# Kernel optimization log

Hardware: AMD Instinct MI355X
Metric: run time of the kernel (lower is better)

Reference implementation:

```python
"""Hybrid diffusion / flow-matching backbone: DEPTH layers of a parallel-branch trunk, run for
(i) a context pass over x_prompt and (ii) one denoising step over x_sample, sharing all weights.

Per layer (sandwich RMSNorm + adaLN modulation on both sub-layers):
  h   = RMSNorm_pre(x) * (1 + scale1) + shift1            (c for latents, learned c_ctx for context)
  one combined input projection h @ w_in -> [q | k | v | fourier | u,v | gate_a | gate_f | gate_c]
  A: 2-D neighbourhood attention (8 heads x 128): latent query -> min(8,ROWS) x 16 clamped grid
     window of latent keys + ALL context keys in one softmax, learned per-head 2-D relative bias
     on the window; context query -> all context keys (no position)
  B: Fourier mixing (4 channel groups x 128): Re(2-D DFT over (positions, group channels))
  C: chunked spatial gating (4 groups x 128): u * (W_s RMSNorm(v) + b) in chunks of 128 positions
  merge: sum_i sigmoid(gate_i) * (branch_i @ w_br_i)  (D_MODEL wide), then @ w_out
  x  += gate1 * RMSNorm_post(mixer)
  x  += gate2 * RMSNorm_post(squared-ReLU MLP(RMSNorm_pre(x) * (1 + scale2) + shift2))

Inputs:
  x_prompt (BATCH, SEQ, D_MODEL)               context tokens of new requests
  x_sample (DEC_BATCH, DEC_SEQ, D_MODEL)       noisy latent tokens (grid DEC_SEQ//GRID_W x GRID_W)
  cache_k, cache_v (DEC_BATCH, DEPTH, PAST_LEN, N_HEADS_A, HEAD_DIM)  cached context keys / values
  c (DEC_BATCH, D_MODEL), c_ctx (D_MODEL,)     conditioning vectors
  weights stacked with leading DEPTH dim
Output tuple:
  y_prompt    (BATCH, SEQ, D_MODEL)
  y_sample    (DEC_BATCH, DEC_SEQ, D_MODEL)
  new_cache_k (BATCH, DEPTH, SEQ, N_HEADS_A, HEAD_DIM)
  new_cache_v (BATCH, DEPTH, SEQ, N_HEADS_A, HEAD_DIM)
"""
import math, functools
import jax, jax.numpy as jnp
from jax import lax

D_MODEL = 2048
BATCH = 32
SEQ = 256
DEPTH = 4
DEC_BATCH = 2
DEC_SEQ = 1024
PAST_LEN = 512

GRID_W = 64
HEAD_DIM = 128
N_HEADS_A = 8
W_A = N_HEADS_A * HEAD_DIM
GROUP_DIM = 128
N_GROUPS_F = 4
W_F = N_GROUPS_F * GROUP_DIM
N_GROUPS_C = 4
W_C = N_GROUPS_C * GROUP_DIM
CHUNK = 128
MAX_WIN_R = 8
WIN_C = 16
QBLK = 128
D_FF = 4 * D_MODEL
N_MOD = 6
IN_WIDTH = 3 * W_A + W_F + 2 * W_C + 3 * D_MODEL
RMS_EPS = 1e-6


def _rmsnorm(x, g):
    x32 = x.astype(jnp.float32)
    y = x32 * lax.rsqrt(jnp.mean(x32 * x32, axis=-1, keepdims=True) + RMS_EPS)
    return (y * g.astype(jnp.float32)).astype(x.dtype)


def _context_attention(q, k, v):
    B, S, H, hd = q.shape
    scale = 1.0 / math.sqrt(hd)
    qb = q.reshape(B, S // QBLK, QBLK, H, hd).transpose(1, 0, 2, 3, 4)

    def one_block(qi):
        s = jnp.einsum('bqhd,bkhd->bhqk', qi, k).astype(jnp.float32) * scale
        p = jax.nn.softmax(s, axis=-1).astype(v.dtype)
        return jnp.einsum('bhqk,bkhd->bqhd', p, v)

    o = lax.map(one_block, qb)
    return o.transpose(1, 0, 2, 3, 4).reshape(B, S, H * hd)


def _neighbourhood_attention(q, k, v, ck, cv, rpb):
    B, N, H, hd = q.shape
    rows = N // GRID_W
    win_r = min(MAX_WIN_R, rows)
    scale = 1.0 / math.sqrt(hd)
    r = jnp.arange(rows)
    r_start = jnp.clip(r - win_r // 2, 0, rows - win_r)
    row_idx = r_start[:, None] + jnp.arange(win_r)[None, :]
    qc = jnp.arange(GRID_W)
    c_start = jnp.clip(qc - WIN_C // 2, 0, GRID_W - WIN_C)
    kc = jnp.arange(GRID_W)
    col_valid = (kc[None, :] >= c_start[:, None]) & (kc[None, :] < c_start[:, None] + WIN_C)
    dr = row_idx - r[:, None] + (MAX_WIN_R - 1)
    dc = jnp.clip(kc[None, :] - qc[:, None], -(WIN_C - 1), WIN_C - 1) + (WIN_C - 1)
    bias = rpb[:, dr[:, None, :, None], dc[None, :, None, :]]
    bias = bias.transpose(1, 2, 0, 3, 4).astype(jnp.float32)

    qg = q.reshape(B, rows, GRID_W, H, hd)
    kg = k.reshape(B, rows, GRID_W, H, hd)
    vg = v.reshape(B, rows, GRID_W, H, hd)
    k_rows = kg[:, row_idx]
    v_rows = vg[:, row_idx]

    s_lat = jnp.einsum('brqhd,brikhd->brqhik', qg, k_rows).astype(jnp.float32) * scale + bias[None]
    s_lat = jnp.where(col_valid[None, None, :, None, None, :], s_lat, -jnp.inf)
    s_ctx = jnp.einsum('brqhd,blhd->brqhl', qg, ck).astype(jnp.float32) * scale
    n_lat = win_r * GRID_W
    s = jnp.concatenate([s_lat.reshape(B, rows, GRID_W, H, n_lat), s_ctx], axis=-1)
    p = jax.nn.softmax(s, axis=-1).astype(v.dtype)
    p_lat = p[..., :n_lat].reshape(B, rows, GRID_W, H, win_r, GRID_W)
    p_ctx = p[..., n_lat:]
    o = (jnp.einsum('brqhik,brikhd->brqhd', p_lat, v_rows)
         + jnp.einsum('brqhl,blhd->brqhd', p_ctx, cv))
    return o.reshape(B, N, H * hd)


def _fourier_mix(f):
    B, N, _ = f.shape
    fg = f.reshape(B, N, N_GROUPS_F, GROUP_DIM).astype(jnp.float32)
    y = jnp.fft.fft2(fg, axes=(1, 3), norm='ortho').real
    return y.astype(f.dtype).reshape(B, N, W_F)


def _spatial_gating(uv, g_sgu, w_sp, b_sp):
    B, N, _ = uv.shape
    uv = jax.nn.gelu(uv, approximate=False)
    u, v = jnp.split(uv, 2, axis=-1)
    v = _rmsnorm(v.reshape(B, N, N_GROUPS_C, GROUP_DIM), g_sgu)
    vc = v.reshape(B, N // CHUNK, CHUNK, N_GROUPS_C, GROUP_DIM)
    s = jnp.einsum('gpq,bcqgd->bcpgd', w_sp, vc) + b_sp.T[:, :, None]
    return u * s.reshape(B, N, W_C)


def _layer(x, mod, attend, w_in, w_br_a, w_br_f, w_br_c, w_out, g_sgu, w_sp, b_sp,
           g_pre_mix, g_post_mix, g_pre_mlp, g_post_mlp, w1, w2):
    sh1, sc1, gt1, sh2, sc2, gt2 = jnp.split(mod, N_MOD, axis=-1)
    B, N, _ = x.shape
    h = _rmsnorm(x, g_pre_mix) * (1.0 + sc1) + sh1
    proj = h @ w_in
    splits = (W_A, 2 * W_A, 3 * W_A, 3 * W_A + W_F, 3 * W_A + W_F + 2 * W_C,
              3 * W_A + W_F + 2 * W_C + D_MODEL, 3 * W_A + W_F + 2 * W_C + 2 * D_MODEL)
    q, k, v, f, uv, ga, gf, gc = jnp.split(proj, splits, axis=-1)
    q = q.reshape(B, N, N_HEADS_A, HEAD_DIM)
    k = k.reshape(B, N, N_HEADS_A, HEAD_DIM)
    v = v.reshape(B, N, N_HEADS_A, HEAD_DIM)
    o_a = attend(q, k, v)
    o_f = _fourier_mix(f)
    o_c = _spatial_gating(uv, g_sgu, w_sp, b_sp)
    merged = (jax.nn.sigmoid(ga) * (o_a @ w_br_a)
              + jax.nn.sigmoid(gf) * (o_f @ w_br_f)
              + jax.nn.sigmoid(gc) * (o_c @ w_br_c))
    x = x + gt1 * _rmsnorm(merged @ w_out, g_post_mix)
    h = _rmsnorm(x, g_pre_mlp) * (1.0 + sc2) + sh2
    ff = jnp.square(jax.nn.relu(h @ w1)) @ w2
    x = x + gt2 * _rmsnorm(ff, g_post_mlp)
    return x, k, v


def setup_inputs(seed: int = 0) -> dict:
    key = jax.random.key(seed)
    ks = jax.random.split(key, 32)

    def nrm(k, shape, scale):
        return jax.random.normal(k, shape, jnp.float32) * scale

    def gain(k, shape):
        return 1.0 + 0.02 * jax.random.normal(k, shape, jnp.float32)

    return {
        "x_prompt": nrm(ks[0], (BATCH, SEQ, D_MODEL), 1.0),
        "x_sample": nrm(ks[1], (DEC_BATCH, DEC_SEQ, D_MODEL), 1.0),
        "cache_k": nrm(ks[2], (DEC_BATCH, DEPTH, PAST_LEN, N_HEADS_A, HEAD_DIM), 1.0),
        "cache_v": nrm(ks[3], (DEC_BATCH, DEPTH, PAST_LEN, N_HEADS_A, HEAD_DIM), 1.0),
        "c": nrm(ks[4], (DEC_BATCH, D_MODEL), 1.0),
        "c_ctx": nrm(ks[5], (D_MODEL,), 1.0),
        "w_ada": nrm(ks[6], (DEPTH, D_MODEL, N_MOD * D_MODEL), 0.5 * D_MODEL ** -0.5),
        "b_ada": nrm(ks[7], (DEPTH, N_MOD * D_MODEL), 0.02),
        "g_pre_mix": gain(ks[8], (DEPTH, D_MODEL)),
        "g_post_mix": gain(ks[9], (DEPTH, D_MODEL)),
        "g_pre_mlp": gain(ks[10], (DEPTH, D_MODEL)),
        "g_post_mlp": gain(ks[11], (DEPTH, D_MODEL)),
        "w_in": nrm(ks[12], (DEPTH, D_MODEL, IN_WIDTH), D_MODEL ** -0.5),
        "rpb": nrm(ks[13], (DEPTH, N_HEADS_A, 2 * MAX_WIN_R - 1, 2 * WIN_C - 1), 0.5),
        "g_sgu": gain(ks[14], (DEPTH, N_GROUPS_C, GROUP_DIM)),
        "w_spatial": nrm(ks[15], (DEPTH, N_GROUPS_C, CHUNK, CHUNK), CHUNK ** -0.5),
        "b_spatial": gain(ks[16], (DEPTH, N_GROUPS_C, CHUNK)),
        "w_br_a": nrm(ks[17], (DEPTH, W_A, D_MODEL), W_A ** -0.5),
        "w_br_f": nrm(ks[18], (DEPTH, W_F, D_MODEL), W_F ** -0.5),
        "w_br_c": nrm(ks[19], (DEPTH, W_C, D_MODEL), W_C ** -0.5),
        "w_out": nrm(ks[20], (DEPTH, D_MODEL, D_MODEL), D_MODEL ** -0.5),
        "w_mlp1": nrm(ks[21], (DEPTH, D_MODEL, D_FF), D_MODEL ** -0.5),
        "w_mlp2": nrm(ks[22], (DEPTH, D_FF, D_MODEL), D_FF ** -0.5),
    }


def reference(x_prompt, x_sample, cache_k, cache_v, c, c_ctx, w_ada, b_ada,
              g_pre_mix, g_post_mix, g_pre_mlp, g_post_mlp, w_in, rpb, g_sgu,
              w_spatial, b_spatial, w_br_a, w_br_f, w_br_c, w_out, w_mlp1, w_mlp2):
    y_p = x_prompt
    y_s = x_sample
    silu_ctx = jax.nn.silu(c_ctx)
    silu_c = jax.nn.silu(c)
    new_k, new_v = [], []
    for l in range(DEPTH):
        shared = (w_in[l], w_br_a[l], w_br_f[l], w_br_c[l], w_out[l], g_sgu[l],
                  w_spatial[l], b_spatial[l], g_pre_mix[l], g_post_mix[l],
                  g_pre_mlp[l], g_post_mlp[l], w_mlp1[l], w_mlp2[l])
        mod_ctx = silu_ctx @ w_ada[l] + b_ada[l]
        mod_lat = (silu_c @ w_ada[l] + b_ada[l])[:, None, :]
        y_p, k_l, v_l = _layer(y_p, mod_ctx, _context_attention, *shared)
        new_k.append(k_l)
        new_v.append(v_l)
        attend_lat = functools.partial(_neighbourhood_attention, ck=cache_k[:, l],
                                       cv=cache_v[:, l], rpb=rpb[l])
        y_s, _, _ = _layer(y_s, mod_lat, attend_lat, *shared)
    new_cache_k = jnp.stack(new_k, axis=1)
    new_cache_v = jnp.stack(new_v, axis=1)
    return (y_p, y_s, new_cache_k, new_cache_v)
```

## Files before the change

### kernel.hip

```cpp
#include <hip/hip_runtime.h>
#include <cstdio>
#include <cstdint>

#ifndef MK_PER_PHASE
#define MK_PER_PHASE 0
#endif

#define LAS __attribute__((address_space(3)))
#define GAS __attribute__((address_space(1)))
typedef unsigned short bf16_t;
typedef short bf16x8 __attribute__((ext_vector_type(8)));
typedef short s16x4 __attribute__((ext_vector_type(4)));
typedef float f32x2 __attribute__((ext_vector_type(2)));
typedef float f32x4 __attribute__((ext_vector_type(4)));
typedef float f32x16 __attribute__((ext_vector_type(16)));
typedef unsigned u32x2 __attribute__((ext_vector_type(2)));
typedef unsigned u32x4 __attribute__((ext_vector_type(4)));

constexpr int D = 2048, M_CTX = 8192, M_LAT = 2048, M = M_CTX + M_LAT, DEPTH = 4;
constexpr int IN_W = 10752, D_FF = 8192, P2W = 7680;
constexpr int P2_F = 0, P2_U = 512, P2_V = 1024, P2_GA = 1536, P2_GF = 3584, P2_GC = 5632;
constexpr int OB_A = 0, OB_F = 1024, OB_C = 1536;
constexpr float RMS_EPS = 1e-6f;
constexpr size_t OUT_YS = (size_t)M_CTX * D, OUT_CK = (size_t)M * D, OUT_CV = OUT_CK + (size_t)32 * 4 * 256 * 1024;

constexpr size_t MiB = 1u << 20;
constexpr size_t WS_CTL = 0, CTL_BYTES = MiB;
constexpr size_t SZ_WIN = (size_t)IN_W * D * 2, SZ_WSQ = (size_t)D * D * 2, SZ_W1 = (size_t)D_FF * D * 2;
constexpr size_t WS_WIN = CTL_BYTES;
constexpr size_t WS_WBR = WS_WIN + 4 * SZ_WIN;
constexpr size_t WS_WOUT = WS_WBR + 4 * SZ_WSQ;
constexpr size_t WS_W1 = WS_WOUT + 4 * SZ_WSQ;
constexpr size_t WS_W2 = WS_W1 + 4 * SZ_W1;
constexpr size_t WS_TW256 = WS_W2 + 4 * SZ_W1;
constexpr size_t WS_TW1024 = WS_TW256 + 256 * 512 * 2;
constexpr size_t WS_WF = WS_TW1024 + 1024 * 2048 * 2;
constexpr size_t WS_WSP = WS_WF + 1024 * 512 * 2;
constexpr size_t WS_CK = WS_WSP + 4 * 4 * 128 * 128 * 2;
constexpr size_t WS_CV = WS_CK + (size_t)2 * 4 * 512 * 1024 * 2;
constexpr size_t WS_MOD = WS_CV + (size_t)2 * 4 * 512 * 1024 * 2;
constexpr size_t WS_H = ((WS_MOD + 4 * 3 * 12288 * 4) + 4095) & ~(size_t)4095;
constexpr size_t WS_QKV = WS_H + (size_t)M * D * 2;
constexpr size_t WS_P2 = WS_QKV + (size_t)3 * M * 1024 * 2;
constexpr size_t WS_FF1 = WS_QKV;
constexpr size_t WS_TT = WS_P2 + (size_t)M * P2W * 2;
constexpr size_t WS_TTL = WS_TT + (size_t)32 * 4 * 128 * 512 * 2;
constexpr size_t WS_OBR = WS_TT + (size_t)M * 1024 * 2;
constexpr size_t WS_MRG = WS_OBR + (size_t)M * D * 2;
constexpr size_t WS_SLAB = WS_MRG + (size_t)M * D * 2;
constexpr size_t WS_MIXB = WS_SLAB + (size_t)4 * M_LAT * D * 4;
constexpr size_t WS_END = WS_MIXB + (size_t)M_CTX * D * 2;
static_assert((size_t)M * D_FF * 2 <= (size_t)3 * M * 1024 * 2 + (size_t)M * P2W * 2, "FF1 overlay fits");
constexpr int CW_BAR = 4096;

constexpr int RING_BYTES = 131072, MISC_OFF = RING_BYTES + 320, LDS_BYTES = 147456;

#define LDS_WAIT() asm volatile("s_waitcnt lgkmcnt(0)" ::: "memory")
#define VM_WAIT() asm volatile("s_waitcnt vmcnt(0)" ::: "memory")

__device__ __forceinline__ unsigned cvt_pk_bf16(float lo, float hi) { unsigned r; asm volatile("v_cvt_pk_bf16_f32 %0, %1, %2" : "=v"(r) : "v"(lo), "v"(hi)); return r; }
__device__ __forceinline__ float bf2f(unsigned short h) { return __uint_as_float((unsigned)h << 16); }
__device__ __forceinline__ float bflo(unsigned w) { return __uint_as_float(w << 16); }
__device__ __forceinline__ float bfhi(unsigned w) { return __uint_as_float(w & 0xffff0000u); }
__device__ __forceinline__ float shx(float v, int o, int lane) { return __int_as_float(__builtin_amdgcn_ds_bpermute((lane ^ o) << 2, __float_as_int(v))); }
__device__ __forceinline__ float wave_sum(float v, int lane) {
#pragma unroll
    for (int o = 1; o < 64; o <<= 1) v += shx(v, o, lane);
    return v;
}

namespace pg8 {
constexpr int BM = 256, BK = 64, HALF = 128, HTB = HALF * BK * 2, STAGE_BYTES = 8 * HTB, NXCD = 8, WGM = 8;
__host__ __device__ __forceinline__ int lds_byte(int r, int c) { const int st = (r >> 4) * 2 + (c >> 5), rr = r & 15, cc = c & 31, ob = rr * 64 + cc * 2; return st * 1024 + (ob ^ (((ob >> 9) & 1) << 5)); }
__host__ __device__ __forceinline__ void stage_rc(int b, int& R, int& C) { const int st = b / 1024, sb = b % 1024, swz = sb ^ (((sb >> 9) & 1) << 5); R = (st >> 1) * 16 + swz / 64; C = (st & 1) * 32 + (swz % 64) / 2; }
__host__ __device__ __forceinline__ int perm32(int rho) { const int n = rho >> 4, i = rho & 15; return 8 * (i >> 2) + 4 * n + (i & 3); }
// ... 1 lines not shown
struct Unit { int pm, pn; const char* a; const char* b; int nt, aux; };
struct Dims { int lda, ldb, K; };

struct TileOrder {
    const char* A; const char* Bt; size_t tA, tB; int nM, nN, nwg, G, c, nt;
    __device__ __forceinline__ void init(const void* A_, size_t lda, const void* Bt_, size_t ldb, int M_, int N_, int K_, int G_, int c_) {
        A = (const char*)A_; Bt = (const char*)Bt_; tA = (size_t)BM * lda * 2; tB = (size_t)BM * ldb * 2; nM = M_ / BM; nN = N_ / BM; nwg = nM * nN; G = G_; c = c_; nt = K_ / BK; }
    __device__ __forceinline__ bool next(int i, Unit& u) const {
        const long L = (long)i * G + c; if (c < 0 || L >= nwg) return false;
        int wgid = (int)L; { const int q = nwg / NXCD, r = nwg % NXCD, xcd = wgid % NXCD, off = wgid / NXCD; wgid = (xcd < r ? xcd * (q + 1) : r * (q + 1) + (xcd - r) * q) + off; }
        const int nig = WGM * nN, gid = wgid / nig, fm = gid * WGM, gsz = (nM - fm) < WGM ? (nM - fm) : WGM;
        u.pm = fm + ((wgid % nig) % gsz); u.pn = (wgid % nig) / gsz; u.a = A + (size_t)u.pm * tA; u.b = Bt + (size_t)u.pn * tB; u.nt = nt; u.aux = 0; return true;
    }
};
struct BatchOrder {
    const char* A; const char* Bt; size_t tA, tB, bB; int nM, nN, nB, G, c, rt0, nt;
    __device__ __forceinline__ bool next(int i, Unit& u) const {
        const long L = (long)i * G + c; if (c < 0 || L >= (long)nB * nM * nN) return false;
        const int b = (int)L / (nM * nN), r = (int)L % (nM * nN), pm = r / nN, pn = r % nN;
        u.a = A + (size_t)pm * tA; u.b = Bt + (size_t)b * bB + (size_t)pn * tB; u.pm = rt0 + b * nM + pm; u.pn = pn; u.nt = nt; u.aux = 0; return true;
    }
};
template <int NSEG, int K1, int K2, int K3> struct BalOrder {
    const char* A; const char* Bt; size_t tA, tB; int c, ntq;
    __device__ __forceinline__ bool next(int i, Unit& u) const {
        const int x = c & 7, s = c >> 3;
        if (i < NSEG) { const int k0 = i == 0 ? 0 : (i == 1 ? K1 : K2), k1 = i == 0 ? K1 : (i == 1 ? K2 : K3);
            u.pm = 4 * x + (s >> 3); u.pn = s & 7; u.a = A + (size_t)u.pm * tA + (size_t)k0 * (BK * 2); u.b = Bt + (size_t)u.pn * tB + (size_t)k0 * (BK * 2); u.nt = k1 - k0; u.aux = i; return true; }
        if (i == NSEG) { const int q = s & 3; u.pm = 32 + x; u.pn = s >> 2; u.a = A + (size_t)u.pm * tA + (size_t)q * ntq * (BK * 2); u.b = Bt + (size_t)u.pn * tB + (size_t)q * ntq * (BK * 2); u.nt = ntq; u.aux = NSEG + q; return true; }
        return false;
    }
};

__device__ __forceinline__ f32x2 gelu_pk(f32x2 v) {
    const f32x2 av = __builtin_elementwise_abs(v), d = av * 0.2316418882f + 1.0f;
    f32x2 t; t.x = __builtin_amdgcn_rcpf(d.x); t.y = __builtin_amdgcn_rcpf(d.y);
    f32x2 q = t * 0.5307027145f + (-0.7265760135f); q = q * t + 0.7107068705f; q = q * t + (-0.142248368f); q = q * t + 0.127414796f; q = q * t;
    const f32x2 s = (v * v) * (-0.72134752044f);
    f32x2 e; e.x = __builtin_amdgcn_exp2f(s.x); e.y = __builtin_amdgcn_exp2f(s.y);
    const f32x2 m = v * (q * e), r = v - m;
    f32x2 o; o.x = v.x < 0.f ? m.x : r.x; o.y = v.y < 0.f ? m.y : r.y; return o;
}
__device__ __forceinline__ float sigmoidf_(float x) { return __builtin_amdgcn_rcpf(1.0f + __builtin_amdgcn_exp2f(-1.4426950408889634f * x)); }

typedef f32x4 Acc[2][2][4][2];
__device__ __forceinline__ u32x4 pack8(f32x4 v0, f32x4 v1) { u32x4 w; w.x = cvt_pk_bf16(v0[0], v0[1]); w.y = cvt_pk_bf16(v0[2], v0[3]); w.z = cvt_pk_bf16(v1[0], v1[1]); w.w = cvt_pk_bf16(v1[2], v1[3]); return w; }

struct EpiProj {
    static constexpr bool PERM = true;
    bf16_t* QKV; bf16_t* P2; float* ck; float* cv;
    __device__ __forceinline__ void operator()(const Acc& acc, const Unit& u, int wr, int wc, int fr, int fq) const {
        const int row0 = u.pm * BM + wr * 64 + fr, colw = wc * 32 + 8 * fq, pn = u.pn;
        if (pn < 12) {
// ... 36 lines not shown
            else { const int tl = tok - M_CTX, b = tl >> 10, n1 = tl & 1023; colp = TTL + ((size_t)(b * 4 + g) * 128) * 2048 + n1; rs = 2048; js = 1024; }
#pragma unroll
            for (int ai = 0; ai < 2; ++ai)
#pragma unroll
                for (int m = 0; m < 4; ++m) { const int k2 = wr * 64 + m * 16 + fr;
                    *(u32x4*)(colp + (size_t)k2 * rs + ai * js) = pack8(acc[ai][bj][m][0], acc[ai][bj][m][1]); } }
    }
};
struct EpiFour2 {
    static constexpr bool PERM = true;
    bf16_t* OBR; float scale;
    __device__ __forceinline__ void operator()(const Acc& acc, const Unit& u, int wr, int wc, int fr, int fq) const {
        const int row0 = u.pm * BM + wr * 64 + fr, col0 = OB_F + u.pn * BM + wc * 32 + 8 * fq;
#pragma unroll
        for (int ai = 0; ai < 2; ++ai)
#pragma unroll
            for (int m = 0; m < 4; ++m) { bf16_t* rowp = OBR + (size_t)(row0 + ai * HALF + m * 16) * D + col0;
#pragma unroll
                for (int bj = 0; bj < 2; ++bj) *(u32x4*)(rowp + bj * HALF) = pack8(acc[ai][bj][m][0] * scale, acc[ai][bj][m][1] * scale); }
    }
};
struct EpiBranch {
    static constexpr bool PERM = true;
    const bf16_t* P2; bf16_t* MRG; float* SLAB;
    __device__ __forceinline__ void operator()(const Acc& acc, const Unit& u, int wr, int wc, int fr, int fq) const {
        const int row0 = u.pm * BM + wr * 64 + fr, col0 = u.pn * BM + wc * 32 + 8 * fq, aux = u.aux;
        const int seg = aux < 3 ? aux : (aux < 5 ? 0 : aux - 4);
        const bf16_t* gate = P2 + (seg == 0 ? P2_GA : (seg == 1 ? P2_GF : P2_GC));
        float* dst = SLAB + (size_t)(aux - 3) * M_LAT * D - (size_t)M_CTX * D;
#pragma unroll
        for (int ai = 0; ai < 2; ++ai)
#pragma unroll
            for (int m = 0; m < 4; ++m) { const size_t row = (size_t)(row0 + ai * HALF + m * 16);
#pragma unroll
                for (int bj = 0; bj < 2; ++bj) { const int col = col0 + bj * HALF;
                    const u32x4 gw = *(const u32x4*)(gate + row * P2W + col);
                    bf16_t* mp = MRG + row * D + col;
                    u32x4 tw = {0u, 0u, 0u, 0u}; if (aux == 1 || aux == 2) tw = *(const u32x4*)mp;
                    f32x4 v0 = acc[ai][bj][m][0], v1 = acc[ai][bj][m][1];
                    v0 = v0 * (f32x4){sigmoidf_(bflo(gw.x)), sigmoidf_(bfhi(gw.x)), sigmoidf_(bflo(gw.y)), sigmoidf_(bfhi(gw.y))};
                    v1 = v1 * (f32x4){sigmoidf_(bflo(gw.z)), sigmoidf_(bfhi(gw.z)), sigmoidf_(bflo(gw.w)), sigmoidf_(bfhi(gw.w))};
                    if (aux < 3) { v0 = v0 + (f32x4){bflo(tw.x), bfhi(tw.x), bflo(tw.y), bfhi(tw.y)}; v1 = v1 + (f32x4){bflo(tw.z), bfhi(tw.z), bflo(tw.w), bfhi(tw.w)};
                        *(u32x4*)mp = pack8(v0, v1); }
                    else { float* tp = dst + row * D + col; *(f32x4*)tp = v0; *(f32x4*)(tp + 4) = v1; } } }
    }
};
struct EpiOut {
    static constexpr bool PERM = true;
    bf16_t* MIXB; float* SLAB;
    __device__ __forceinline__ void operator()(const Acc& acc, const Unit& u, int wr, int wc, int fr, int fq) const {
        const int row0 = u.pm * BM + wr * 64 + fr, col0 = u.pn * BM + wc * 32 + 8 * fq, aux = u.aux;
        float* dst = SLAB + (size_t)(aux - 1) * M_LAT * D - (size_t)M_CTX * D;
#pragma unroll
        for (int ai = 0; ai < 2; ++ai)
#pragma unroll
            for (int m = 0; m < 4; ++m) { const size_t row = (size_t)(row0 + ai * HALF + m * 16);
#pragma unroll
                for (int bj = 0; bj < 2; ++bj) { const int col = col0 + bj * HALF;
                    if (aux == 0) *(u32x4*)(MIXB + row * D + col) = pack8(acc[ai][bj][m][0], acc[ai][bj][m][1]);
                    else { float* tp = dst + row * D + col; *(f32x4*)tp = acc[ai][bj][m][0]; *(f32x4*)(tp + 4) = acc[ai][bj][m][1]; } } }
    }
};
struct EpiF32 {
    static constexpr bool PERM = false;
    float* O; int ldc;
    __device__ __forceinline__ void operator()(const Acc& acc, const Unit& u, int wr, int wc, int fr, int fq) const {
        const int row0 = u.pm * BM + wr * 64 + fr, col0 = u.pn * BM + wc * 32 + 4 * fq;
#pragma unroll
        for (int ai = 0; ai < 2; ++ai)
#pragma unroll
            for (int m = 0; m < 4; ++m) { float* rowp = O + (size_t)(row0 + ai * HALF + m * 16) * ldc + col0;
#pragma unroll
                for (int bj = 0; bj < 2; ++bj)
#pragma unroll
                    for (int n = 0; n < 2; ++n) *(f32x4*)(rowp + bj * HALF + n * 16) = acc[ai][bj][m][n]; }
    }
};
struct EpiRelu2 {
    static constexpr bool PERM = true;
    bf16_t* O; int ldc;
    __device__ __forceinline__ void operator()(const Acc& acc, const Unit& u, int wr, int wc, int fr, int fq) const {
        const int row0 = u.pm * BM + wr * 64 + fr, col0 = u.pn * BM + wc * 32 + 8 * fq;
#pragma unroll
// ... 339 lines not shown
    const int c = lane & 7;
#pragma unroll
    for (int j = 0; j < 4; ++j) { const int n = (lane >> 3) + 8 * j; const LAS float* s = scr + (8 * c) * 33 + n;
        u32x4 o; o.x = cvt_pk_bf16(s[0 * 33], s[1 * 33]); o.y = cvt_pk_bf16(s[2 * 33], s[3 * 33]); o.z = cvt_pk_bf16(s[4 * 33], s[5 * 33]); o.w = cvt_pk_bf16(s[6 * 33], s[7 * 33]);
        *(u32x4*)(WT + (size_t)(n0 + n) * ldt + koff + k0 + 8 * c) = o; }
    LDS_WAIT(); asm volatile("" ::: "memory");
}
__device__ __forceinline__ bf16_t f2bf(float v) { return (bf16_t)(cvt_pk_bf16(v, 0.f) & 0xffffu); }

__device__ __forceinline__ void p0_weights(Frame& F) {
    refresh(F); KArgs A = kargs(); unsigned char* ws = A->ws;
    LAS float* scr = (LAS float*)(F.lds + F.wave * 16384);
    const int gw = F.bx * 8 + F.wave, NGW = F.G * 8;
    constexpr int I_IN = 32 * 336, I_BA = 16 * 64, I_BF = 8 * 64, I_BC = 8 * 64, I_OUT = 32 * 64, I_1 = 32 * 256, I_2 = 128 * 64, NPL = I_IN + I_BA + I_BF + I_BC + I_OUT + I_1 + I_2;
    for (int it = gw; it < DEPTH * NPL; it += NGW) {
        const int l = it / NPL; int r = it % NPL;
        const float* W; int N; bf16_t* WT; int ldt = D, koff = 0;
        if (r < I_IN) { W = A->in[I_WIN] + (size_t)l * D * IN_W; N = IN_W; WT = (bf16_t*)(ws + WS_WIN + l * SZ_WIN); }
        else if ((r -= I_IN) < I_BA) { W = A->in[I_WBRA] + (size_t)l * 1024 * D; N = D; WT = (bf16_t*)(ws + WS_WBR + l * SZ_WSQ); }
        else if ((r -= I_BA) < I_BF) { W = A->in[I_WBRF] + (size_t)l * 512 * D; N = D; WT = (bf16_t*)(ws + WS_WBR + l * SZ_WSQ); koff = 1024; }
        else if ((r -= I_BF) < I_BC) { W = A->in[I_WBRC] + (size_t)l * 512 * D; N = D; WT = (bf16_t*)(ws + WS_WBR + l * SZ_WSQ); koff = 1536; }
        else if ((r -= I_BC) < I_OUT) { W = A->in[I_WOUT] + (size_t)l * D * D; N = D; WT = (bf16_t*)(ws + WS_WOUT + l * SZ_WSQ); }
        else if ((r -= I_OUT) < I_1) { W = A->in[I_W1] + (size_t)l * D * D_FF; N = D_FF; WT = (bf16_t*)(ws + WS_W1 + l * SZ_W1); }
        else { r -= I_1; W = A->in[I_W2] + (size_t)l * D_FF * D; N = D; WT = (bf16_t*)(ws + WS_W2 + l * SZ_W1); ldt = D_FF; }
        tr_item(W, N, WT, ldt, koff, scr, r, F.lane);
    }
}
__device__ __forceinline__ void p0_tables(Frame& F) {
    refresh(F); KArgs A = kargs(); unsigned char* ws = A->ws;
    const int gt = F.bx * 512 + F.tid, GT = F.G * 512;
    bf16_t* tw256 = (bf16_t*)(ws + WS_TW256); bf16_t* tw1024 = (bf16_t*)(ws + WS_TW1024); bf16_t* wf = (bf16_t*)(ws + WS_WF);
    for (int i = gt; i < 256 * 512; i += GT) { const int k1 = i >> 9, cc = i & 511, n = cc & 255, ph = (k1 * n) & 255; const float a = (float)ph * (1.0f / 256.0f);
        tw256[i] = f2bf(cc < 256 ? __builtin_amdgcn_cosf(a) : -__builtin_amdgcn_sinf(a)); }
    for (int i = gt; i < 1024 * 2048; i += GT) { const int k1 = i >> 11, cc = i & 2047, n = cc & 1023, ph = (k1 * n) & 1023; const float a = (float)ph * (1.0f / 1024.0f);
        tw1024[i] = f2bf(cc < 1024 ? __builtin_amdgcn_cosf(a) : -__builtin_amdgcn_sinf(a)); }
    for (int i = gt; i < 1024 * 512; i += GT) { const int m = i >> 9, cc = i & 511, g = m >> 8, j = (m >> 7) & 1, k2 = m & 127, g2 = cc >> 7, n2 = cc & 127, ph = (k2 * n2) & 127; const float a = (float)ph * (1.0f / 128.0f);
        wf[i] = f2bf((g == g2) ? (j ? __builtin_amdgcn_sinf(a) : __builtin_amdgcn_cosf(a)) : 0.f); }
    { const f32x4* s = (const f32x4*)A->in[I_WSP]; u32x4* d = (u32x4*)(ws + WS_WSP);
      for (int i = gt; i < 4 * 4 * 128 * 128 / 8; i += GT) d[i] = pg8::pack8(s[2 * i], s[2 * i + 1]); }
    { const f32x4* s = (const f32x4*)A->in[I_CK]; u32x4* d = (u32x4*)(ws + WS_CK);
      for (int i = gt; i < 2 * 4 * 512 * 1024 / 8; i += GT) d[i] = pg8::pack8(s[2 * i], s[2 * i + 1]); }
    { const f32x4* s = (const f32x4*)A->in[I_CV]; u32x4* d = (u32x4*)(ws + WS_CV);
      for (int i = gt; i < 2 * 4 * 512 * 1024 / 8; i += GT) d[i] = pg8::pack8(s[2 * i], s[2 * i + 1]); }
}
__device__ __forceinline__ void p0_mod(Frame& F) {
    refresh(F); KArgs A = kargs();
    __syncthreads();
// ... 40 lines not shown
        for (int e = 0; e < 2; ++e) { const f32x4 gg = *(const f32x4*)(g + c + 4 * e), s1 = *(const f32x4*)(sc + c + 4 * e), s0 = *(const f32x4*)(sh + c + 4 * e); h[e] = v[2 * j + e] * rstd * gg * (1.0f + s1) + s0; }
        *(u32x4*)(hrow + c) = pg8::pack8(h[0], h[1]); }
}
__device__ __forceinline__ float sumsq8(const f32x4 (&v)[8], int lane) {
    float s = 0.f;
#pragma unroll
    for (int j = 0; j < 8; ++j) s += (v[j][0] * v[j][0] + v[j][1] * v[j][1]) + (v[j][2] * v[j][2] + v[j][3] * v[j][3]);
    return wave_sum(s, lane);
}
__device__ __forceinline__ void p1_norm0(Frame& F) {
    refresh(F); KArgs A = kargs();
    const int gw = F.bx * 8 + F.wave, NGW = F.G * 8;
    const float* MOD = (const float*)(A->ws + WS_MOD); bf16_t* H = (bf16_t*)(A->ws + WS_H);
    const float* xp = A->in[I_XP]; const float* xs = A->in[I_XS]; const float* gpm = A->in[I_GPREMIX]; float* out = A->out;
    for (int m = gw; m < M; m += NGW) {
        const float* src = m < M_CTX ? xp + (size_t)m * D : xs + (size_t)(m - M_CTX) * D;
        f32x4 v[8]; load_row_f32(v, src, F.lane);
        const float rstd = __builtin_amdgcn_rsqf(sumsq8(v, F.lane) * (1.0f / D) + RMS_EPS);
        store_row_f32(out + (size_t)m * D, v, F.lane);
        const float* mv = MOD + (size_t)mod_index(m) * 12288;
        norm_mod_store(v, rstd, gpm, mv + 1 * D, mv + 0 * D, H + (size_t)m * D, F.lane);
    }
}
__device__ __forceinline__ void load_y(f32x4 (&y)[8], int m, const bf16_t* MIXB, const float* SLAB, int lane) {
    if (m < M_CTX) {
        const bf16_t* r = MIXB + (size_t)m * D;
#pragma unroll
        for (int j = 0; j < 4; ++j) { const u32x4 w = *(const u32x4*)(r + 8 * (lane + 64 * j));
            y[2 * j] = (f32x4){bflo(w.x), bfhi(w.x), bflo(w.y), bfhi(w.y)}; y[2 * j + 1] = (f32x4){bflo(w.z), bfhi(w.z), bflo(w.w), bfhi(w.w)}; }
    } else {
        const float* r = SLAB + (size_t)(m - M_CTX) * D;
        load_row_f32(y, r, lane);
#pragma unroll
        for (int q = 1; q < 4; ++q) { f32x4 t[8]; load_row_f32(t, r + (size_t)q * M_LAT * D, lane);
#pragma unroll
            for (int j = 0; j < 8; ++j) y[j] = y[j] + t[j]; }
    }
}
__device__ __forceinline__ void thin_phase(Frame& F, int i_gpost, int l, int gate_off, int i_gnext, int ln, int sc_off, int sh_off) {
    refresh(F); KArgs A = kargs();
    const int gw = F.bx * 8 + F.wave, NGW = F.G * 8;
    bf16_t* H = (bf16_t*)(A->ws + WS_H); const bf16_t* MIXB = (const bf16_t*)(A->ws + WS_MIXB); const float* SLAB = (const float*)(A->ws + WS_SLAB); float* out = A->out;
    const float* g_post = A->in[i_gpost] + l * D; const float* modc = (const float*)(A->ws + WS_MOD) + (size_t)l * 3 * 12288;
    const float* g_next = i_gnext >= 0 ? A->in[i_gnext] + ln * D : nullptr; const float* modn = (const float*)(A->ws + WS_MOD) + (size_t)ln * 3 * 12288;
    f32x4 xa[8], ya[8], xb[8], yb[8];
    int m = gw;
    if (m < M) { load_row_f32(xa, out + (size_t)m * D, F.lane); load_y(ya, m, MIXB, SLAB, F.lane); }
#define THIN_ROW(X, Y, mm) do { const int mi = mod_index(mm); float* xr = out + (size_t)(mm) * D; \
        const float r1 = __builtin_amdgcn_rsqf(sumsq8(Y, F.lane) * (1.0f / D) + RMS_EPS); \
        const float* gt = modc + (size_t)mi * 12288 + gate_off; \
        _Pragma("unroll") for (int j = 0; j < 4; ++j) _Pragma("unroll") for (int e = 0; e < 2; ++e) { const int c = 8 * (F.lane + 64 * j) + 4 * e; \
            X[2 * j + e] = X[2 * j + e] + *(const f32x4*)(gt + c) * (Y[2 * j + e] * r1 * *(const f32x4*)(g_post + c)); } \
        store_row_f32(xr, X, F.lane); \
        if (g_next) { const float r2 = __builtin_amdgcn_rsqf(sumsq8(X, F.lane) * (1.0f / D) + RMS_EPS); const float* mv = modn + (size_t)mi * 12288; \
            norm_mod_store(X, r2, g_next, mv + sc_off, mv + sh_off, H + (size_t)(mm) * D, F.lane); } } while (0)
    while (m < M) {
        const int m1 = m + NGW;
        if (m1 < M) { load_row_f32(xb, out + (size_t)m1 * D, F.lane); load_y(yb, m1, MIXB, SLAB, F.lane); }
        THIN_ROW(xa, ya, m);
        if (m1 >= M) break;
        const int m2 = m1 + NGW;
        if (m2 < M) { load_row_f32(xa, out + (size_t)m2 * D, F.lane); load_y(ya, m2, MIXB, SLAB, F.lane); }
        THIN_ROW(xb, yb, m1);
        m = m2;
    }
#undef THIN_ROW
}
__device__ __forceinline__ void merge_latent(Frame& F) {
    refresh(F); KArgs A = kargs();
    const float* SLAB = (const float*)(A->ws + WS_SLAB); bf16_t* MRG = (bf16_t*)(A->ws + WS_MRG) + (size_t)M_CTX * D;
    for (int i = F.bx * 512 + F.tid; i < M_LAT * D / 8; i += F.G * 512) {
        f32x4 a = ((const f32x4*)SLAB)[2 * i], b = ((const f32x4*)SLAB)[2 * i + 1];
#pragma unroll
        for (int q = 1; q < 4; ++q) { const f32x4* p = (const f32x4*)(SLAB + (size_t)q * M_LAT * D); a = a + p[2 * i]; b = b + p[2 * i + 1]; }
        ((u32x4*)MRG)[i] = pg8::pack8(a, b);
    }
}

__device__ __forceinline__ void sg_unit(Frame& F, KArgs A, int l, int unit) {
    const int c = unit >> 2, g = unit & 3, row0 = c * 128;
    const bf16_t* P2 = (const bf16_t*)(A->ws + WS_P2); bf16_t* OBR = (bf16_t*)(A->ws + WS_OBR);
    LAS bf16_t* vT = (LAS bf16_t*)F.lds;
    {
        const int pos = F.tid >> 2, d0 = (F.tid & 3) * 32;
        const bf16_t* vp = P2 + (size_t)(row0 + pos) * P2W + P2_V + g * 128 + d0;
        u32x4 w[4];
#pragma unroll
        for (int i = 0; i < 4; ++i) w[i] = ((const u32x4*)vp)[i];
        float v[32];
#pragma unroll
        for (int i = 0; i < 4; ++i)
#pragma unroll
            for (int e = 0; e < 4; ++e) { v[i * 8 + e * 2] = bflo(w[i][e]); v[i * 8 + e * 2 + 1] = bfhi(w[i][e]); }
        float ss = 0.f;
#pragma unroll
        for (int i = 0; i < 32; ++i) ss += v[i] * v[i];
        ss += shx(ss, 1, F.lane); ss += shx(ss, 2, F.lane);
// ... 94 lines not shown
                    const int kr0 = j == 0 ? 0 : (j == 1 ? 0 : (j == 2 ? 4 : 8)), nt0 = (j == 0 || j == 3) ? 8 : 12;
                    __syncthreads();
                    { const int t = fresh_tid(); if (t < 465) ((float*)(F.ldsg + att::OFF_RPB))[t] = A->in[I_RPB][(l * 8 + h) * 465 + t] * (1.0f / att::SCALE); }
                    __syncthreads();
                    const size_t r0 = (size_t)M_CTX + b * 1024;
                    const bf16_t* Qb = QKV + (r0 + 256 * j) * 1024 + h * 128;
                    const bf16_t* K0 = QKV + (size_t)M * 1024 + (r0 + kr0 * 64) * 1024 + h * 128;
                    const bf16_t* K1 = (const bf16_t*)(ws + WS_CK) + ((size_t)(b * 4 + l) * 512) * 1024 + h * 128;
                    const bf16_t* V1 = (const bf16_t*)(ws + WS_CV) + ((size_t)(b * 4 + l) * 512) * 1024 + h * 128;
                    att::body<true>(Qb, K0, K0 + (size_t)M * 1024, nt0, K1, V1, nt0 + 8, OBR + (r0 + 256 * j) * D + OB_A + h * 128, F.ldsg, kr0, 4 * j);
                }
                __syncthreads();
            }
            {
                refresh(F); KArgs A = kargs();
                const int u0 = F.bx < 160 ? 2 * (F.bx - 80) : 160 + 5 * (F.bx - 160), nu = F.bx < 80 ? 0 : (F.bx < 160 ? 2 : (F.bx < 192 ? 5 : 0));
                for (int k = 0; k < nu; ++k) sg_unit(F, A, l, u0 + k);
            }
            SEAM(pb + 2);
        }
        if (IN(pb + 3)) {
            refresh(F); KArgs A = kargs(); unsigned char* ws = A->ws;
            pg8::Dims g{D, D, D};
            typedef pg8::BalOrder<3, 16, 24, 32> BO3; BO3 S{(const char*)(ws + WS_OBR), (const char*)(ws + WS_WBR + l * SZ_WSQ), (size_t)256 * D * 2, (size_t)256 * D * 2, F.bx, 8};
            pg8::EpiBranch E{(const bf16_t*)(ws + WS_P2), (bf16_t*)(ws + WS_MRG), (float*)(ws + WS_SLAB)};
            pg8::gemm_phase<pg8::EpiBranch, BO3, true>(F.lds, g, S, E);
            SEAM(pb + 3);
        }
        if (IN(pb + 4)) { merge_latent(F); SEAM(pb + 4); }
        if (IN(pb + 5)) {
            refresh(F); KArgs A = kargs(); unsigned char* ws = A->ws;
            pg8::Dims g{D, D, D};
            typedef pg8::BalOrder<1, 32, 0, 0> BO1; BO1 S{(const char*)(ws + WS_MRG), (const char*)(ws + WS_WOUT + l * SZ_WSQ), (size_t)256 * D * 2, (size_t)256 * D * 2, F.bx, 8};
            pg8::EpiOut E{(bf16_t*)(ws + WS_MIXB), (float*)(ws + WS_SLAB)};
            pg8::gemm_phase<pg8::EpiOut, BO1, true>(F.lds, g, S, E);
            SEAM(pb + 5);
        }
        if (IN(pb + 6)) {
            thin_phase(F, I_GPOSTMIX, l, 2 * D, I_GPREMLP, l, 4 * D, 3 * D);
            SEAM(pb + 6);
        }
        if (IN(pb + 7)) {
            refresh(F); KArgs A = kargs(); unsigned char* ws = A->ws;
            pg8::Dims g{D, D, D}; pg8::TileOrder S; S.init(ws + WS_H, D, ws + WS_W1 + l * SZ_W1, D, M, D_FF, D, F.G, F.bx);
            pg8::EpiRelu2 E{(bf16_t*)(ws + WS_FF1), D_FF}; pg8::gemm_phase<pg8::EpiRelu2, pg8::TileOrder, true>(F.lds, g, S, E);
            SEAM(pb + 7);
        }
        if (IN(pb + 8)) {
            refresh(F); KArgs A = kargs(); unsigned char* ws = A->ws;
            pg8::Dims g{D_FF, D_FF, D_FF};
            typedef pg8::BalOrder<1, 128, 0, 0> BO1; BO1 S{(const char*)(ws + WS_FF1), (const char*)(ws + WS_W2 + l * SZ_W1), (size_t)256 * D_FF * 2, (size_t)256 * D_FF * 2, F.bx, 32};
            pg8::EpiOut E{(bf16_t*)(ws + WS_MIXB), (float*)(ws + WS_SLAB)};
            pg8::gemm_phase<pg8::EpiOut, BO1, true>(F.lds, g, S, E);
            SEAM(pb + 8);
        }
        if (IN(pb + 9)) {
            const bool nx = l + 1 < DEPTH;
            thin_phase(F, I_GPOSTMLP, l, 5 * D, nx ? I_GPREMIX : -1, nx ? l + 1 : l, 1 * D, 0);
            SEAM(pb + 9);
        }
    }
#undef IN
#undef SEAM
}

extern "C" void kernel_launch(void* const* d_in, const int* in_sizes, int n_in, void* d_out, int out_size, void* d_ws, size_t ws_size, hipStream_t stream) {
    static int grid = 0;
    if (grid == 0) {
        if (n_in != 23 || out_size != (int)(OUT_CV + (size_t)32 * 4 * 256 * 1024) || ws_size < WS_END) {
            fprintf(stderr, "kernel_launch: shape mismatch: n_in %d out %d ws %zu (need %zu); nothing launched\n", n_in, out_size, ws_size, (size_t)WS_END); grid = -1; return; }
        int dev = 0, cus = 0, per_cu = 0;
        if (hipGetDevice(&dev) != hipSuccess || hipDeviceGetAttribute(&cus, hipDeviceAttributeMultiprocessorCount, dev) != hipSuccess) { fprintf(stderr, "kernel_launch: device query failed\n"); grid = -1; return; }
        if (hipFuncSetAttribute((const void*)fwd, hipFuncAttributeMaxDynamicSharedMemorySize, LDS_BYTES) != hipSuccess) { fprintf(stderr, "kernel_launch: hipFuncSetAttribute failed\n"); grid = -1; return; }
        if (hipOccupancyMaxActiveBlocksPerMultiprocessor(&per_cu, (const void*)fwd, 512, LDS_BYTES) != hipSuccess || per_cu < 1)
            fprintf(stderr, "kernel_launch: note: occupancy query reports %d workgroups per CU\n", per_cu);
// ... 18 lines not shown
```

Baseline: 6.114 ms.

## Store split-K partial slabs in bf16 and rotate per-workgroup unit order

Split-K partial results for the latent rows are now written to the slab as bf16 instead of fp32. This halves the traffic of the partial-sum writes and of the later reductions in merge_latent and load_y. BalOrder gains a per-workgroup rotation so neighbouring workgroups start on different K-segments, and the branch epilogue batches its gate and merge loads ahead of the math. The first segment in each rotation writes MRG directly while later ones read-modify-write it. Rounding partial sums to bf16 adds precision loss, and an FF leading-dimension constant (LDF) is introduced for possible padding, though it is currently zero.

After: 5.973 ms. 1.02x faster.

```diff
diff --git a/kernel.hip b/kernel.hip
--- a/kernel.hip
+++ b/kernel.hip
@@ -18,7 +18,7 @@
 typedef unsigned u32x4 __attribute__((ext_vector_type(4)));
 
 constexpr int D = 2048, M_CTX = 8192, M_LAT = 2048, M = M_CTX + M_LAT, DEPTH = 4;
-constexpr int IN_W = 10752, D_FF = 8192, P2W = 7680;
+constexpr int IN_W = 10752, D_FF = 8192, LDF = D_FF + 0, P2W = 7680;
 constexpr int P2_F = 0, P2_U = 512, P2_V = 1024, P2_GA = 1536, P2_GF = 3584, P2_GC = 5632;
 constexpr int OB_A = 0, OB_F = 1024, OB_C = 1536;
 constexpr float RMS_EPS = 1e-6f;
@@ -26,13 +26,13 @@
 
 constexpr size_t MiB = 1u << 20;
 constexpr size_t WS_CTL = 0, CTL_BYTES = MiB;
-constexpr size_t SZ_WIN = (size_t)IN_W * D * 2, SZ_WSQ = (size_t)D * D * 2, SZ_W1 = (size_t)D_FF * D * 2;
+constexpr size_t SZ_WIN = (size_t)IN_W * D * 2, SZ_WSQ = (size_t)D * D * 2, SZ_W1 = (size_t)D_FF * D * 2, SZ_W2 = (size_t)D * LDF * 2;
 constexpr size_t WS_WIN = CTL_BYTES;
 constexpr size_t WS_WBR = WS_WIN + 4 * SZ_WIN;
 constexpr size_t WS_WOUT = WS_WBR + 4 * SZ_WSQ;
 constexpr size_t WS_W1 = WS_WOUT + 4 * SZ_WSQ;
 constexpr size_t WS_W2 = WS_W1 + 4 * SZ_W1;
-constexpr size_t WS_TW256 = WS_W2 + 4 * SZ_W1;
+constexpr size_t WS_TW256 = WS_W2 + 4 * SZ_W2;
 constexpr size_t WS_TW1024 = WS_TW256 + 256 * 512 * 2;
 constexpr size_t WS_WF = WS_TW1024 + 1024 * 2048 * 2;
 constexpr size_t WS_WSP = WS_WF + 1024 * 512 * 2;
@@ -50,7 +50,7 @@
 constexpr size_t WS_SLAB = WS_MRG + (size_t)M * D * 2;
 constexpr size_t WS_MIXB = WS_SLAB + (size_t)4 * M_LAT * D * 4;
 constexpr size_t WS_END = WS_MIXB + (size_t)M_CTX * D * 2;
-static_assert((size_t)M * D_FF * 2 <= (size_t)3 * M * 1024 * 2 + (size_t)M * P2W * 2, "FF1 overlay fits");
+static_assert((size_t)M * LDF * 2 <= (size_t)3 * M * 1024 * 2 + (size_t)M * P2W * 2, "FF1 overlay fits");
 constexpr int CW_BAR = 4096;
 
 constexpr int RING_BYTES = 131072, MISC_OFF = RING_BYTES + 320, LDS_BYTES = 147456;
@@ -98,13 +98,15 @@
     }
 };
 template <int NSEG, int K1, int K2, int K3> struct BalOrder {
-    const char* A; const char* Bt; size_t tA, tB; int c, ntq;
+    const char* A; const char* Bt; size_t tA, tB; int c, ntq, rot;
     __device__ __forceinline__ bool next(int i, Unit& u) const {
         const int x = c & 7, s = c >> 3;
-        if (i < NSEG) { const int k0 = i == 0 ? 0 : (i == 1 ? K1 : K2), k1 = i == 0 ? K1 : (i == 1 ? K2 : K3);
-            u.pm = 4 * x + (s >> 3); u.pn = s & 7; u.a = A + (size_t)u.pm * tA + (size_t)k0 * (BK * 2); u.b = Bt + (size_t)u.pn * tB + (size_t)k0 * (BK * 2); u.nt = k1 - k0; u.aux = i; return true; }
-        if (i == NSEG) { const int q = s & 3; u.pm = 32 + x; u.pn = s >> 2; u.a = A + (size_t)u.pm * tA + (size_t)q * ntq * (BK * 2); u.b = Bt + (size_t)u.pn * tB + (size_t)q * ntq * (BK * 2); u.nt = ntq; u.aux = NSEG + q; return true; }
-        return false;
+        if (i > NSEG) return false;
+        int j = i + rot; if (j > NSEG) j -= NSEG + 1;
+        if (j < NSEG) { const int k0 = j == 0 ? 0 : (j == 1 ? K1 : K2), k1 = j == 0 ? K1 : (j == 1 ? K2 : K3);
+            const bool first = (rot == NSEG) ? (i == 1) : (i == 0);
+            u.pm = 4 * x + (s >> 3); u.pn = s & 7; u.a = A + (size_t)u.pm * tA + (size_t)k0 * (BK * 2); u.b = Bt + (size_t)u.pn * tB + (size_t)k0 * (BK * 2); u.nt = k1 - k0; u.aux = j | (first ? 8 : 0); return true; }
+        const int q = s & 3; u.pm = 32 + x; u.pn = s >> 2; u.a = A + (size_t)u.pm * tA + (size_t)q * ntq * (BK * 2); u.b = Bt + (size_t)u.pn * tB + (size_t)q * ntq * (BK * 2); u.nt = ntq; u.aux = 16 + q; return true;
     }
 };
 
@@ -187,43 +189,49 @@
 };
 struct EpiBranch {
     static constexpr bool PERM = true;
-    const bf16_t* P2; bf16_t* MRG; float* SLAB;
+    const bf16_t* P2; bf16_t* MRG; bf16_t* SLAB;
     __device__ __forceinline__ void operator()(const Acc& acc, const Unit& u, int wr, int wc, int fr, int fq) const {
         const int row0 = u.pm * BM + wr * 64 + fr, col0 = u.pn * BM + wc * 32 + 8 * fq, aux = u.aux;
-        const int seg = aux < 3 ? aux : (aux < 5 ? 0 : aux - 4);
+        const bool piece = aux >= 16, rmw = !piece && !(aux & 8);
+        const int q = aux - 16, seg = piece ? (q < 2 ? 0 : q - 1) : (aux & 7);
         const bf16_t* gate = P2 + (seg == 0 ? P2_GA : (seg == 1 ? P2_GF : P2_GC));
-        float* dst = SLAB + (size_t)(aux - 3) * M_LAT * D - (size_t)M_CTX * D;
-#pragma unroll
-        for (int ai = 0; ai < 2; ++ai)
-#pragma unroll
-            for (int m = 0; m < 4; ++m) { const size_t row = (size_t)(row0 + ai * HALF + m * 16);
-#pragma unroll
-                for (int bj = 0; bj < 2; ++bj) { const int col = col0 + bj * HALF;
-                    const u32x4 gw = *(const u32x4*)(gate + row * P2W + col);
-                    bf16_t* mp = MRG + row * D + col;
-                    u32x4 tw = {0u, 0u, 0u, 0u}; if (aux == 1 || aux == 2) tw = *(const u32x4*)mp;
+        bf16_t* dst = piece ? SLAB + (size_t)q * M_LAT * D - (size_t)M_CTX * D : MRG;
+#pragma unroll
+        for (int ai = 0; ai < 2; ++ai) {
+            u32x4 gw[4][2], tw[4][2];
+#pragma unroll
+            for (int m = 0; m < 4; ++m)
+#pragma unroll
+                for (int bj = 0; bj < 2; ++bj) { const size_t row = (size_t)(row0 + ai * HALF + m * 16); const int col = col0 + bj * HALF;
+                    gw[m][bj] = *(const u32x4*)(gate + row * P2W + col);
+                    tw[m][bj] = (u32x4){0u, 0u, 0u, 0u}; if (rmw) tw[m][bj] = *(const u32x4*)(MRG + row * D + col); }
+            __builtin_amdgcn_sched_barrier(0);
+#pragma unroll
+            for (int m = 0; m < 4; ++m)
+#pragma unroll
+                for (int bj = 0; bj < 2; ++bj) { const size_t row = (size_t)(row0 + ai * HALF + m * 16); const int col = col0 + bj * HALF;
+                    const u32x4 g4 = gw[m][bj], t4 = tw[m][bj];
                     f32x4 v0 = acc[ai][bj][m][0], v1 = acc[ai][bj][m][1];
-                    v0 = v0 * (f32x4){sigmoidf_(bflo(gw.x)), sigmoidf_(bfhi(gw.x)), sigmoidf_(bflo(gw.y)), sigmoidf_(bfhi(gw.y))};
-                    v1 = v1 * (f32x4){sigmoidf_(bflo(gw.z)), sigmoidf_(bfhi(gw.z)), sigmoidf_(bflo(gw.w)), sigmoidf_(bfhi(gw.w))};
-                    if (aux < 3) { v0 = v0 + (f32x4){bflo(tw.x), bfhi(tw.x), bflo(tw.y), bfhi(tw.y)}; v1 = v1 + (f32x4){bflo(tw.z), bfhi(tw.z), bflo(tw.w), bfhi(tw.w)};
-                        *(u32x4*)mp = pack8(v0, v1); }
-                    else { float* tp = dst + row * D + col; *(f32x4*)tp = v0; *(f32x4*)(tp + 4) = v1; } } }
+                    v0 = v0 * (f32x4){sigmoidf_(bflo(g4.x)), sigmoidf_(bfhi(g4.x)), sigmoidf_(bflo(g4.y)), sigmoidf_(bfhi(g4.y))};
+                    v1 = v1 * (f32x4){sigmoidf_(bflo(g4.z)), sigmoidf_(bfhi(g4.z)), sigmoidf_(bflo(g4.w)), sigmoidf_(bfhi(g4.w))};
+                    v0 = v0 + (f32x4){bflo(t4.x), bfhi(t4.x), bflo(t4.y), bfhi(t4.y)}; v1 = v1 + (f32x4){bflo(t4.z), bfhi(t4.z), bflo(t4.w), bfhi(t4.w)};
+                    *(u32x4*)(dst + row * D + col) = pack8(v0, v1); }
+            __builtin_amdgcn_sched_barrier(0);
+        }
     }
 };
 struct EpiOut {
     static constexpr bool PERM = true;
-    bf16_t* MIXB; float* SLAB;
+    bf16_t* MIXB; bf16_t* SLAB;
     __device__ __forceinline__ void operator()(const Acc& acc, const Unit& u, int wr, int wc, int fr, int fq) const {
         const int row0 = u.pm * BM + wr * 64 + fr, col0 = u.pn * BM + wc * 32 + 8 * fq, aux = u.aux;
-        float* dst = SLAB + (size_t)(aux - 1) * M_LAT * D - (size_t)M_CTX * D;
+        bf16_t* dst = aux >= 16 ? SLAB + (size_t)(aux - 16) * M_LAT * D - (size_t)M_CTX * D : MIXB;
 #pragma unroll
         for (int ai = 0; ai < 2; ++ai)
 #pragma unroll
             for (int m = 0; m < 4; ++m) { const size_t row = (size_t)(row0 + ai * HALF + m * 16);
 #pragma unroll
-                for (int bj = 0; bj < 2; ++bj) { const int col = col0 + bj * HALF;
-                    if (aux == 0) *(u32x4*)(MIXB + row * D + col) = pack8(acc[ai][bj][m][0], acc[ai][bj][m][1]);
-                    else { float* tp = dst + row * D + col; *(f32x4*)tp = acc[ai][bj][m][0]; *(f32x4*)(tp + 4) = acc[ai][bj][m][1]; } } }
+                for (int bj = 0; bj < 2; ++bj) *(u32x4*)(dst + row * D + col0 + bj * HALF) = pack8(acc[ai][bj][m][0], acc[ai][bj][m][1]); }
     }
 };
 struct EpiF32 {
@@ -609,7 +617,7 @@
         else if ((r -= I_BF) < I_BC) { W = A->in[I_WBRC] + (size_t)l * 512 * D; N = D; WT = (bf16_t*)(ws + WS_WBR + l * SZ_WSQ); koff = 1536; }
         else if ((r -= I_BC) < I_OUT) { W = A->in[I_WOUT] + (size_t)l * D * D; N = D; WT = (bf16_t*)(ws + WS_WOUT + l * SZ_WSQ); }
         else if ((r -= I_OUT) < I_1) { W = A->in[I_W1] + (size_t)l * D * D_FF; N = D_FF; WT = (bf16_t*)(ws + WS_W1 + l * SZ_W1); }
-        else { r -= I_1; W = A->in[I_W2] + (size_t)l * D_FF * D; N = D; WT = (bf16_t*)(ws + WS_W2 + l * SZ_W1); ldt = D_FF; }
+        else { r -= I_1; W = A->in[I_W2] + (size_t)l * D_FF * D; N = D; WT = (bf16_t*)(ws + WS_W2 + l * SZ_W2); ldt = LDF; }
         tr_item(W, N, WT, ldt, koff, scr, r, F.lane);
     }
 }
@@ -696,25 +704,30 @@
         norm_mod_store(v, rstd, gpm, mv + 1 * D, mv + 0 * D, H + (size_t)m * D, F.lane);
     }
 }
-__device__ __forceinline__ void load_y(f32x4 (&y)[8], int m, const bf16_t* MIXB, const float* SLAB, int lane) {
+__device__ __forceinline__ void load_y(f32x4 (&y)[8], int m, const bf16_t* MIXB, const bf16_t* SLAB, int lane) {
     if (m < M_CTX) {
         const bf16_t* r = MIXB + (size_t)m * D;
 #pragma unroll
         for (int j = 0; j < 4; ++j) { const u32x4 w = *(const u32x4*)(r + 8 * (lane + 64 * j));
             y[2 * j] = (f32x4){bflo(w.x), bfhi(w.x), bflo(w.y), bfhi(w.y)}; y[2 * j + 1] = (f32x4){bflo(w.z), bfhi(w.z), bflo(w.w), bfhi(w.w)}; }
     } else {
-        const float* r = SLAB + (size_t)(m - M_CTX) * D;
-        load_row_f32(y, r, lane);
-#pragma unroll
-        for (int q = 1; q < 4; ++q) { f32x4 t[8]; load_row_f32(t, r + (size_t)q * M_LAT * D, lane);
-#pragma unroll
-            for (int j = 0; j < 8; ++j) y[j] = y[j] + t[j]; }
+        const bf16_t* r = SLAB + (size_t)(m - M_CTX) * D;
+        u32x4 w[4][4];
+#pragma unroll
+        for (int q = 0; q < 4; ++q)
+#pragma unroll
+            for (int j = 0; j < 4; ++j) w[q][j] = *(const u32x4*)(r + (size_t)q * M_LAT * D + 8 * (lane + 64 * j));
+#pragma unroll
+        for (int j = 0; j < 4; ++j) { f32x4 a = {0.f, 0.f, 0.f, 0.f}, b = a;
+#pragma unroll
+            for (int q = 0; q < 4; ++q) { const u32x4 v = w[q][j]; a = a + (f32x4){bflo(v.x), bfhi(v.x), bflo(v.y), bfhi(v.y)}; b = b + (f32x4){bflo(v.z), bfhi(v.z), bflo(v.w), bfhi(v.w)}; }
+            y[2 * j] = a; y[2 * j + 1] = b; }
     }
 }
 __device__ __forceinline__ void thin_phase(Frame& F, int i_gpost, int l, int gate_off, int i_gnext, int ln, int sc_off, int sh_off) {
     refresh(F); KArgs A = kargs();
     const int gw = F.bx * 8 + F.wave, NGW = F.G * 8;
-    bf16_t* H = (bf16_t*)(A->ws + WS_H); const bf16_t* MIXB = (const bf16_t*)(A->ws + WS_MIXB); const float* SLAB = (const float*)(A->ws + WS_SLAB); float* out = A->out;
+    bf16_t* H = (bf16_t*)(A->ws + WS_H); const bf16_t* MIXB = (const bf16_t*)(A->ws + WS_MIXB); const bf16_t* SLAB = (const bf16_t*)(A->ws + WS_SLAB); float* out = A->out;
     const float* g_post = A->in[i_gpost] + l * D; const float* modc = (const float*)(A->ws + WS_MOD) + (size_t)l * 3 * 12288;
     const float* g_next = i_gnext >= 0 ? A->in[i_gnext] + ln * D : nullptr; const float* modn = (const float*)(A->ws + WS_MOD) + (size_t)ln * 3 * 12288;
     f32x4 xa[8], ya[8], xb[8], yb[8];
@@ -742,11 +755,11 @@
 }
 __device__ __forceinline__ void merge_latent(Frame& F) {
     refresh(F); KArgs A = kargs();
-    const float* SLAB = (const float*)(A->ws + WS_SLAB); bf16_t* MRG = (bf16_t*)(A->ws + WS_MRG) + (size_t)M_CTX * D;
+    const bf16_t* SLAB = (const bf16_t*)(A->ws + WS_SLAB); bf16_t* MRG = (bf16_t*)(A->ws + WS_MRG) + (size_t)M_CTX * D;
     for (int i = F.bx * 512 + F.tid; i < M_LAT * D / 8; i += F.G * 512) {
-        f32x4 a = ((const f32x4*)SLAB)[2 * i], b = ((const f32x4*)SLAB)[2 * i + 1];
-#pragma unroll
-        for (int q = 1; q < 4; ++q) { const f32x4* p = (const f32x4*)(SLAB + (size_t)q * M_LAT * D); a = a + p[2 * i]; b = b + p[2 * i + 1]; }
+        f32x4 a = {0.f, 0.f, 0.f, 0.f}, b = a;
+#pragma unroll
+        for (int q = 0; q < 4; ++q) { const u32x4 v = ((const u32x4*)(SLAB + (size_t)q * M_LAT * D))[i]; a = a + (f32x4){bflo(v.x), bfhi(v.x), bflo(v.y), bfhi(v.y)}; b = b + (f32x4){bflo(v.z), bfhi(v.z), bflo(v.w), bfhi(v.w)}; }
         ((u32x4*)MRG)[i] = pg8::pack8(a, b);
     }
 }
@@ -887,8 +900,8 @@
         if (IN(pb + 3)) {
             refresh(F); KArgs A = kargs(); unsigned char* ws = A->ws;
             pg8::Dims g{D, D, D};
-            typedef pg8::BalOrder<3, 16, 24, 32> BO3; BO3 S{(const char*)(ws + WS_OBR), (const char*)(ws + WS_WBR + l * SZ_WSQ), (size_t)256 * D * 2, (size_t)256 * D * 2, F.bx, 8};
-            pg8::EpiBranch E{(const bf16_t*)(ws + WS_P2), (bf16_t*)(ws + WS_MRG), (float*)(ws + WS_SLAB)};
+            typedef pg8::BalOrder<3, 16, 24, 32> BO3; BO3 S{(const char*)(ws + WS_OBR), (const char*)(ws + WS_WBR + l * SZ_WSQ), (size_t)256 * D * 2, (size_t)256 * D * 2, F.bx, 8, (F.bx >> 3) & 3};
+            pg8::EpiBranch E{(const bf16_t*)(ws + WS_P2), (bf16_t*)(ws + WS_MRG), (bf16_t*)(ws + WS_SLAB)};
             pg8::gemm_phase<pg8::EpiBranch, BO3, true>(F.lds, g, S, E);
             SEAM(pb + 3);
         }
@@ -896,8 +909,8 @@
         if (IN(pb + 5)) {
             refresh(F); KArgs A = kargs(); unsigned char* ws = A->ws;
             pg8::Dims g{D, D, D};
-            typedef pg8::BalOrder<1, 32, 0, 0> BO1; BO1 S{(const char*)(ws + WS_MRG), (const char*)(ws + WS_WOUT + l * SZ_WSQ), (size_t)256 * D * 2, (size_t)256 * D * 2, F.bx, 8};
-            pg8::EpiOut E{(bf16_t*)(ws + WS_MIXB), (float*)(ws + WS_SLAB)};
+            typedef pg8::BalOrder<1, 32, 0, 0> BO1; BO1 S{(const char*)(ws + WS_MRG), (const char*)(ws + WS_WOUT + l * SZ_WSQ), (size_t)256 * D * 2, (size_t)256 * D * 2, F.bx, 8, (F.bx >> 3) & 1};
+            pg8::EpiOut E{(bf16_t*)(ws + WS_MIXB), (bf16_t*)(ws + WS_SLAB)};
             pg8::gemm_phase<pg8::EpiOut, BO1, true>(F.lds, g, S, E);
             SEAM(pb + 5);
         }
@@ -908,14 +921,14 @@
         if (IN(pb + 7)) {
             refresh(F); KArgs A = kargs(); unsigned char* ws = A->ws;
             pg8::Dims g{D, D, D}; pg8::TileOrder S; S.init(ws + WS_H, D, ws + WS_W1 + l * SZ_W1, D, M, D_FF, D, F.G, F.bx);
-            pg8::EpiRelu2 E{(bf16_t*)(ws + WS_FF1), D_FF}; pg8::gemm_phase<pg8::EpiRelu2, pg8::TileOrder, true>(F.lds, g, S, E);
+            pg8::EpiRelu2 E{(bf16_t*)(ws + WS_FF1), LDF}; pg8::gemm_phase<pg8::EpiRelu2, pg8::TileOrder, true>(F.lds, g, S, E);
             SEAM(pb + 7);
         }
         if (IN(pb + 8)) {
             refresh(F); KArgs A = kargs(); unsigned char* ws = A->ws;
-            pg8::Dims g{D_FF, D_FF, D_FF};
-            typedef pg8::BalOrder<1, 128, 0, 0> BO1; BO1 S{(const char*)(ws + WS_FF1), (const char*)(ws + WS_W2 + l * SZ_W1), (size_t)256 * D_FF * 2, (size_t)256 * D_FF * 2, F.bx, 32};
-            pg8::EpiOut E{(bf16_t*)(ws + WS_MIXB), (float*)(ws + WS_SLAB)};
+            pg8::Dims g{LDF, LDF, D_FF};
+            typedef pg8::BalOrder<1, 128, 0, 0> BO1; BO1 S{(const char*)(ws + WS_FF1), (const char*)(ws + WS_W2 + l * SZ_W2), (size_t)256 * LDF * 2, (size_t)256 * LDF * 2, F.bx, 32, (F.bx >> 3) & 1};
+            pg8::EpiOut E{(bf16_t*)(ws + WS_MIXB), (bf16_t*)(ws + WS_SLAB)};
             pg8::gemm_phase<pg8::EpiOut, BO1, true>(F.lds, g, S, E);
             SEAM(pb + 8);
         }
```
